# Kernel tuning notes

Measured on AMD Instinct MI355X. Metric: run time of the kernel, lower is better.

The kernel has to match this reference:

```python
"""Hybrid autoregressive decoder trunk of DEPTH layers. Each layer is one pre-RMSNorm mixer sub-layer in which two token mixers run in parallel on the same normalised input: (A) stick-breaking attention and (B) native sparse attention (compressed / selected / sliding-window branches). Each mixer output is multiplied by a SiLU gate path of its own width, projected up to D_MODEL, and the two are merged by per-channel sigmoid gates computed from the input. One output projection and a residual add follow.
Inputs: x (BATCH, SEQ, D_MODEL) float32; positions (BATCH, SEQ) int32; per-layer weights stacked on a leading DEPTH axis.
Output: (BATCH, SEQ, D_MODEL).
"""
import jax, jax.numpy as jnp
from jax import lax
import numpy as np

D_MODEL = 1024
BATCH = 16
SEQ = 2048
DEPTH = 4

HEAD_DIM = 64
SB_HEADS = 8
SB_WIDTH = SB_HEADS * HEAD_DIM
NSA_HEADS = 8
NSA_KV_HEADS = 2
NSA_GROUP = NSA_HEADS // NSA_KV_HEADS
NSA_WIDTH = NSA_HEADS * HEAD_DIM
NSA_KV_WIDTH = NSA_KV_HEADS * HEAD_DIM
NSA_BRANCHES = 3
CMP_LEN = 32
CMP_STRIDE = 16
CMP_HIDDEN = 256
SEL_BLOCK = 64
SEL_TOP_N = 8
WINDOW = 512
Q_BLOCK = 128
ROPE_THETA = 10000.0
NORM_EPS = 1e-6
FORCED_BONUS = 1e4
NEG_INF = -1e30

IN_SPLITS = (SB_WIDTH, SB_WIDTH, SB_WIDTH, SB_WIDTH,
             NSA_WIDTH,
             NSA_KV_WIDTH, NSA_KV_WIDTH,
             NSA_KV_WIDTH, NSA_KV_WIDTH,
             NSA_KV_WIDTH, NSA_KV_WIDTH,
             NSA_BRANCHES * NSA_HEADS,
             NSA_WIDTH,
             D_MODEL, D_MODEL)
N_IN = 4 * SB_WIDTH + NSA_WIDTH + 6 * NSA_KV_WIDTH + NSA_BRANCHES * NSA_HEADS + NSA_WIDTH + 2 * D_MODEL


def rms_norm(x, g):
    xf = x.astype(jnp.float32)
    y = xf * lax.rsqrt(jnp.mean(xf * xf, axis=-1, keepdims=True) + NORM_EPS)
    return (y * g.astype(jnp.float32)).astype(x.dtype)


def rope(x, pos):
    half = HEAD_DIM // 2
    inv_freq = ROPE_THETA ** (-jnp.arange(half, dtype=jnp.float32) / half)
    ang = pos.astype(jnp.float32)[:, None, :, None] * inv_freq
    cos, sin = jnp.cos(ang), jnp.sin(ang)
    xf = x.astype(jnp.float32)
    x1, x2 = xf[..., :half], xf[..., half:]
    return jnp.concatenate([x1 * cos - x2 * sin, x2 * cos + x1 * sin], axis=-1).astype(x.dtype)


def split_heads(t, n):
    b, l, _ = t.shape
    return t.reshape(b, l, n, HEAD_DIM).transpose(0, 2, 1, 3)


def merge_heads(t):
    b, n, l, d = t.shape
    return t.transpose(0, 2, 1, 3).reshape(b, l, n * d)


def masked_softmax(s, mask):
    return jax.nn.softmax(jnp.where(mask, s.astype(jnp.float32), NEG_INF), axis=-1)


def stick_breaking_attention(q, k, v):
    s_len = q.shape[2]
    scale = HEAD_DIM ** -0.5
    outs = []
    for i in range(s_len // Q_BLOCK):
        end = (i + 1) * Q_BLOCK
        qb = q[:, :, i * Q_BLOCK:end]
        kb, vb = k[:, :, :end], v[:, :, :end]
        z = jnp.einsum('bhqd,bhkd->bhqk', qb, kb).astype(jnp.float32) * scale
        t = i * Q_BLOCK + jnp.arange(Q_BLOCK)
        s = jnp.arange(end)
        mask = s[None, :] < t[:, None]
        log_1m = jnp.where(mask, jax.nn.log_sigmoid(-z), 0.0)
        between = lax.cumsum(log_1m, axis=3, reverse=True) - log_1m
        w = jnp.where(mask, jnp.exp(jax.nn.log_sigmoid(z) + between), 0.0)
        outs.append(jnp.einsum('bhqk,bhkd->bhqd', w.astype(vb.dtype), vb))
    return jnp.concatenate(outs, axis=2)


def compress_blocks(x, idx, pe, w1, b1, w2):
    blocks = x[:, :, idx] + pe
    flat = blocks.reshape(blocks.shape[:3] + (CMP_LEN * HEAD_DIM,))
    return jax.nn.silu(flat @ w1 + b1) @ w2


def nsa_attention(q, k_cmp, v_cmp, k_slc, v_slc, k_win, v_win, branch_gate, pos,
                  k_cmp_norm_g, cmp_pe, cmp_w1, cmp_b1, cmp_w2):
    b, _, s_len, _ = q.shape
    g_n, r_n = NSA_KV_HEADS, NSA_GROUP
    scale = HEAD_DIM ** -0.5
    t = jnp.arange(s_len)
    qg = q.reshape(b, g_n, r_n, s_len, HEAD_DIM)

    n_cmp = (s_len - CMP_LEN) // CMP_STRIDE + 1
    cmp_start = jnp.arange(n_cmp) * CMP_STRIDE
    idx = cmp_start[:, None] + jnp.arange(CMP_LEN)[None, :]
    kc = compress_blocks(k_cmp, idx, cmp_pe[0], cmp_w1[0], cmp_b1[0], cmp_w2[0])
    vc = compress_blocks(v_cmp, idx, cmp_pe[1], cmp_w1[1], cmp_b1[1], cmp_w2[1])
    kc = rope(rms_norm(kc, k_cmp_norm_g), jnp.mean(pos[:, idx].astype(jnp.float32), axis=-1))
    s_cmp = jnp.einsum('bgrqd,bgcd->bgrqc', qg, kc) * scale
    mask_c = (cmp_start + CMP_LEN - 1)[None, :] <= t[:, None]
    p_cmp = masked_softmax(s_cmp, mask_c) * jnp.any(mask_c, axis=-1)[:, None]
    o_cmp = jnp.einsum('bgrqc,bgcd->bgrqd', p_cmp.astype(vc.dtype), vc)

    n_sel = s_len // SEL_BLOCK
    top_n = min(SEL_TOP_N, n_sel)
    sel_start = jnp.arange(n_sel) * SEL_BLOCK
    overlap = ((cmp_start[:, None] < sel_start[None, :] + SEL_BLOCK)
               & (cmp_start[:, None] + CMP_LEN > sel_start[None, :])).astype(jnp.float32)
    imp = jnp.einsum('bgrqc,cj->bgqj', p_cmp, overlap)
    cur = t // SEL_BLOCK
    j = jnp.arange(n_sel)
    forced = (j[None, :] == 0) | (j[None, :] == cur[:, None]) | (j[None, :] == cur[:, None] - 1)
    imp = jnp.where(sel_start[None, :] <= t[:, None],
                    imp + jnp.where(forced, FORCED_BONUS, 0.0), NEG_INF)
    _, sel_idx = lax.top_k(imp, top_n)

    nb = s_len // Q_BLOCK
    q_blocks = qg.reshape(b, g_n, r_n, nb, Q_BLOCK, HEAD_DIM).transpose(3, 0, 1, 2, 4, 5)
    idx_blocks = sel_idx.reshape(b, g_n, nb, Q_BLOCK, top_n).transpose(2, 0, 1, 3, 4)
    pad = ((0, 0), (0, 0), (WINDOW, 0), (0, 0))
    kw_pad, vw_pad = jnp.pad(k_win, pad), jnp.pad(v_win, pad)
    gather = jax.vmap(jax.vmap(lambda arr, ii: arr[ii]))
    n_keys = top_n * SEL_BLOCK

    def block_step(args):
        qb, ib, i = args
        tq = i * Q_BLOCK + jnp.arange(Q_BLOCK)
        tok = (ib[..., None] * SEL_BLOCK + jnp.arange(SEL_BLOCK)).reshape(b, g_n, Q_BLOCK * n_keys)
        ks = gather(k_slc, tok).reshape(b, g_n, Q_BLOCK, n_keys, HEAD_DIM)
        vs = gather(v_slc, tok).reshape(b, g_n, Q_BLOCK, n_keys, HEAD_DIM)
        tok = tok.reshape(b, g_n, Q_BLOCK, n_keys)
        ss = jnp.einsum('bgrqd,bgqkd->bgrqk', qb, ks) * scale
        ps = masked_softmax(ss, (tok <= tq[:, None])[:, :, None])
        o_s = jnp.einsum('bgrqk,bgqkd->bgrqd', ps.astype(vs.dtype), vs)
        kw = lax.dynamic_slice_in_dim(kw_pad, i * Q_BLOCK, WINDOW + Q_BLOCK, axis=2)
        vw = lax.dynamic_slice_in_dim(vw_pad, i * Q_BLOCK, WINDOW + Q_BLOCK, axis=2)
        p = i * Q_BLOCK - WINDOW + jnp.arange(WINDOW + Q_BLOCK)
        mw = (p[None, :] <= tq[:, None]) & (p[None, :] > tq[:, None] - WINDOW) & (p[None, :] >= 0)
        sw = jnp.einsum('bgrqd,bgkd->bgrqk', qb, kw) * scale
        pw = masked_softmax(sw, mw)
        o_w = jnp.einsum('bgrqk,bgkd->bgrqd', pw.astype(vw.dtype), vw)
        return o_s, o_w

    o_slc, o_win = lax.map(block_step, (q_blocks, idx_blocks, jnp.arange(nb)))
    o_slc = o_slc.transpose(1, 2, 3, 0, 4, 5).reshape(b, g_n, r_n, s_len, HEAD_DIM)
    o_win = o_win.transpose(1, 2, 3, 0, 4, 5).reshape(b, g_n, r_n, s_len, HEAD_DIM)

    gates = jax.nn.sigmoid(branch_gate.astype(jnp.float32)).reshape(b, s_len, NSA_BRANCHES, g_n, r_n)
    gates = gates.transpose(2, 0, 3, 4, 1)[..., None]
    o = gates[0] * o_cmp + gates[1] * o_slc + gates[2] * o_win
    return o.transpose(0, 3, 1, 2, 4).reshape(b, s_len, NSA_WIDTH)


def hybrid_layer(x, pos, norm_g, w_in, q_norm_g, k_norm_g, cmp_pe, cmp_w1, cmp_b1, cmp_w2,
                 w_up_a, w_up_b, w_out):
    h = rms_norm(x, norm_g)
    proj = h @ w_in
    (sb_q, sb_k, sb_v, sb_z, n_q, n_kc, n_vc, n_ks, n_vs, n_kw, n_vw,
     n_gate, n_z, gate_a, gate_b) = jnp.split(proj, list(np.cumsum(IN_SPLITS)[:-1]), axis=-1)

    o_a = stick_breaking_attention(split_heads(sb_q, SB_HEADS), split_heads(sb_k, SB_HEADS),
                                   split_heads(sb_v, SB_HEADS))
    y_a = merge_heads(o_a) * jax.nn.silu(sb_z)

    q = rope(rms_norm(split_heads(n_q, NSA_HEADS), q_norm_g), pos)
    k_slc = rope(rms_norm(split_heads(n_ks, NSA_KV_HEADS), k_norm_g[1]), pos)
    k_win = rope(rms_norm(split_heads(n_kw, NSA_KV_HEADS), k_norm_g[2]), pos)
    o_b = nsa_attention(q, split_heads(n_kc, NSA_KV_HEADS), split_heads(n_vc, NSA_KV_HEADS),
                        k_slc, split_heads(n_vs, NSA_KV_HEADS),
                        k_win, split_heads(n_vw, NSA_KV_HEADS),
                        n_gate, pos, k_norm_g[0], cmp_pe, cmp_w1, cmp_b1, cmp_w2)
    y_b = o_b * jax.nn.silu(n_z)

    merged = jax.nn.sigmoid(gate_a) * (y_a @ w_up_a) + jax.nn.sigmoid(gate_b) * (y_b @ w_up_b)
    return (x + merged @ w_out).astype(x.dtype)


def setup_inputs(seed: int = 0) -> dict:
    key = jax.random.key(seed)
    ks = jax.random.split(key, 14)
    f32 = jnp.float32
    x = jax.random.normal(ks[0], (BATCH, SEQ, D_MODEL), f32)
    offsets = jax.random.randint(ks[1], (BATCH, 1), 0, SEQ, dtype=jnp.int32)
    positions = (jnp.arange(SEQ, dtype=jnp.int32)[None, :] + offsets).astype(jnp.int32)
    norm_g = 1.0 + 0.02 * jax.random.normal(ks[2], (DEPTH, D_MODEL), f32)
    w_in = jax.random.normal(ks[3], (DEPTH, D_MODEL, N_IN), f32) * D_MODEL ** -0.5
    q_norm_g = 1.0 + 0.02 * jax.random.normal(ks[4], (DEPTH, HEAD_DIM), f32)
    k_norm_g = 1.0 + 0.02 * jax.random.normal(ks[5], (DEPTH, NSA_BRANCHES, HEAD_DIM), f32)
    cmp_pe = 0.1 * jax.random.normal(ks[6], (DEPTH, 2, CMP_LEN, HEAD_DIM), f32)
    cmp_w1 = jax.random.normal(ks[7], (DEPTH, 2, CMP_LEN * HEAD_DIM, CMP_HIDDEN), f32) * (CMP_LEN * HEAD_DIM) ** -0.5
    cmp_b1 = 0.01 * jax.random.normal(ks[8], (DEPTH, 2, CMP_HIDDEN), f32)
    cmp_w2 = jax.random.normal(ks[9], (DEPTH, 2, CMP_HIDDEN, HEAD_DIM), f32) * CMP_HIDDEN ** -0.5
    w_up_a = jax.random.normal(ks[10], (DEPTH, SB_WIDTH, D_MODEL), f32) * SB_WIDTH ** -0.5
    w_up_b = jax.random.normal(ks[11], (DEPTH, NSA_WIDTH, D_MODEL), f32) * NSA_WIDTH ** -0.5
    w_out = jax.random.normal(ks[12], (DEPTH, D_MODEL, D_MODEL), f32) * D_MODEL ** -0.5
    return {'x': x, 'positions': positions, 'norm_g': norm_g, 'w_in': w_in,
            'q_norm_g': q_norm_g, 'k_norm_g': k_norm_g, 'cmp_pe': cmp_pe,
            'cmp_w1': cmp_w1, 'cmp_b1': cmp_b1, 'cmp_w2': cmp_w2,
            'w_up_a': w_up_a, 'w_up_b': w_up_b, 'w_out': w_out}


def reference(x, positions, norm_g, w_in, q_norm_g, k_norm_g, cmp_pe, cmp_w1, cmp_b1, cmp_w2,
              w_up_a, w_up_b, w_out):
    for layer in range(DEPTH):
        x = hybrid_layer(x, positions, norm_g[layer], w_in[layer], q_norm_g[layer], k_norm_g[layer],
                         cmp_pe[layer], cmp_w1[layer], cmp_b1[layer], cmp_w2[layer],
                         w_up_a[layer], w_up_b[layer], w_out[layer])
    return x
```

## Files before the change

kernel.hip:

```cpp
#include <hip/hip_runtime.h>
#include <hip/hip_cooperative_groups.h>
#include <cstdio>
#include <cstdint>
namespace cg = cooperative_groups;

typedef unsigned short bf16_t;
typedef short bf16x8 __attribute__((ext_vector_type(8)));
typedef float f32x4 __attribute__((ext_vector_type(4)));
typedef float f32x2 __attribute__((ext_vector_type(2)));
typedef unsigned u32x4 __attribute__((ext_vector_type(4)));
typedef unsigned u32x2 __attribute__((ext_vector_type(2)));
typedef __bf16 bf16x2_t __attribute__((ext_vector_type(2)));

#define DI __device__ __forceinline__
#define MFMA16(a, b, c) __builtin_amdgcn_mfma_f32_16x16x32_bf16((a), (b), (c), 0, 0, 0)

constexpr int D_MODEL = 1024, BATCH = 16, SEQ = 2048, DEPTH = 4, NTOK = BATCH * SEQ;
constexpr int N_IN = 5912, NP = 6144, NT_IN = 24;
constexpr int NTHR = 512;
constexpr int LDX = D_MODEL + 64;
constexpr int NCMP = 127;
constexpr float NORM_EPS = 1e-6f;

DI unsigned pk2(float lo, float hi) { f32x2 v = {lo, hi}; bf16x2_t b = __builtin_convertvector(v, bf16x2_t); return __builtin_bit_cast(unsigned, b); }
// ... 133 lines not shown
    __syncthreads();
  }
}

DI void zero_acc(f32x4 (&acc)[8][4]) {
#pragma unroll
  for (int i = 0; i < 8; ++i)
#pragma unroll
    for (int j = 0; j < 4; ++j) acc[i][j] = (f32x4){0.f, 0.f, 0.f, 0.f};
}

struct Slot { int xcd, slot; };
DI bool tile_order(const Slot sl, int it, int nN, int& mt, int& nt) {
  const int xcd = sl.xcd, slot = sl.slot, SL = gridDim.x >> 3;
  const int q = slot + it * SL, per = 8 * nN;
  if (q >= 2 * per) return false;
  const int mg = q / per, e = q - mg * per;
  nt = e >> 3; mt = xcd * 16 + mg * 8 + (e & 7);
  return true;
}

DI int inmap(int c) {
  if (c < 1024) return c;
  if (c < 1536) return c + 512;
  if (c < 2048) return c + 512;
  if (c < 2304) return c + 512;
  if (c < 2432) return c + 512;
  if (c < 2560) return c + 640;
  if (c < 3072) return c + 792;
  if (c < 4096) return c + 792;
  if (c < 5120) return c + 792;
  if (c < 5376) return c < 5144 ? c - 1792 : -1;
  if (c < 5888) return c - 4352;
  if (c < 6016) return c - 2944;
  return c - 2816;
}

DI void tr_tile(const float* __restrict__ src, int ld, int K, int k0, int n0, bool use_map, const float* __restrict__ scale, bf16_t* __restrict__ dst, int ldd, float* tile) {
  const int tid = my_tid();
  {
    const int nl = tid & 63, kk = tid >> 6;
    int n = n0 + nl; asm volatile("" : "+v"(n));
    const int sc = use_map ? inmap(n) : n;
#pragma unroll
    for (int r = 0; r < 8; ++r) {
      const int k = k0 + r * 8 + kk;
      float v = 0.f;
      if (sc >= 0) { v = src[(long)k * ld + sc]; if (scale) v *= scale[k]; }
      tile[(r * 8 + kk) * 65 + nl] = v;
    }
  }
  __syncthreads();
  {
    const int nl = tid >> 3, ks = tid & 7;
    unsigned o[4];
#pragma unroll
    for (int e = 0; e < 4; ++e) o[e] = pk2(tile[(ks * 8 + 2 * e) * 65 + nl], tile[(ks * 8 + 2 * e + 1) * 65 + nl]);
    *(u32x4*)(dst + (long)(n0 + nl) * ldd + k0 + ks * 8) = (u32x4){o[0], o[1], o[2], o[3]};
  }
  __syncthreads();
}

DI void tr_job(const float* src, int ld, int K, int N, bool use_map, const float* scale, bf16_t* dst, int ldd, float* tile) {
  const int nk = K >> 6, nn = N >> 6;
  for (int t = blockIdx.x; t < nk * nn; t += gridDim.x) tr_tile(src, ld, K, (t % nk) * 64, (t / nk) * 64, use_map, scale, dst, ldd, tile);
}

DI void convert_weights(const Params& p0, int l, unsigned char* lds, int which) {
  const Params p = relaunder(p0);
  float* tile = (float*)lds;
  if (which & 1) {
    tr_job(p.w_in + (long)l * D_MODEL * N_IN, N_IN, D_MODEL, NP, true, p.norm_g + l * D_MODEL, p.wt_in(), LDX, tile);
    for (int kv = 0; kv < 2; ++kv) {
      tr_job(p.cmp_w1 + (long)(l * 2 + kv) * 2048 * 256, 256, 2048, 256, false, nullptr, p.w1t() + (long)kv * 256 * 2048, 2048, tile);
      tr_job(p.cmp_w2 + (long)(l * 2 + kv) * 256 * 64, 64, 256, 64, false, nullptr, p.w2t() + (long)kv * 64 * 256, 256, tile);
    }
    tr_job(p.w_up_a + (long)l * 512 * 1024, 1024, 512, 1024, false, nullptr, p.wupa_t(), 512, tile);
    tr_job(p.w_up_b + (long)l * 512 * 1024, 1024, 512, 1024, false, nullptr, p.wupb_t(), 512, tile);
  }
  if (which & 2) tr_job(p.w_out + (long)l * 1024 * 1024, 1024, 1024, 1024, false, nullptr, p.wout_t(), 1024, tile);
}

DI void phase_prologue(const Params& p, unsigned char* lds) {
  const int tid = my_tid();
  convert_weights(p, 0, lds, 3);
  {
    const int lane = tid & 63;
    for (int wi = blockIdx.x * 8 + (tid >> 6); wi < DEPTH * 2 * 16 * 4; wi += gridDim.x * 8) {
      const int jq = wi & 3, kq = (wi >> 2) & 15, it = wi >> 6;
      const float* w1 = p.cmp_w1 + (long)it * 2048 * 256 + (long)kq * 128 * 256 + jq * 64 + lane; const float* pe = p.cmp_pe + (long)it * 2048 + kq * 128;
      float s0 = kq == 0 ? p.cmp_b1[it * 256 + jq * 64 + lane] : 0.f, s1 = 0.f, s2 = 0.f, s3 = 0.f;
#pragma unroll 4
      for (int k = 0; k < 128; k += 4) {
        s0 += pe[k] * w1[(long)k * 256]; s1 += pe[k + 1] * w1[(long)(k + 1) * 256]; s2 += pe[k + 2] * w1[(long)(k + 2) * 256]; s3 += pe[k + 3] * w1[(long)(k + 3) * 256];
      }
      p.b1eff()[(it * 16 + kq) * 256 + jq * 64 + lane] = (s0 + s1) + (s2 + s3);
    }
  }
  if (blockIdx.x == 1 && tid < DEPTH * 3) {
    const int l = tid / 3, br = tid % 3;
    float mq = 0.f, mk = 0.f;
    for (int d = 0; d < 64; ++d) { mq = fmaxf(mq, fabsf(p.q_norm_g[l * 64 + d])); mk = fmaxf(mk, fabsf(p.k_norm_g[(l * 3 + br) * 64 + d])); }
    p.mfix()[l * 4 + br] = 8.f * 1.44269504089f * mq * mk * 1.02f + 0.25f;
  }
  if (blockIdx.x == 0) { for (int i = tid; i < DEPTH * 64; i += NTHR) p.qng()[i] = p.q_norm_g[i]; for (int i = tid; i < DEPTH * 192; i += NTHR) p.kng()[i] = p.k_norm_g[i]; }
  const long gtid = (long)blockIdx.x * NTHR + tid, gn = (long)gridDim.x * NTHR;
  for (long i = gtid; i < (long)NTOK * 32; i += gn) {
    const int f = (int)(i & 31); const long tok = i >> 5;
    const float ang = (float)p.pos[tok] * inv_freq(f);
    float sn, cs; sincos_acc(ang, sn, cs);
    p.cosT()[i] = cs; p.sinT()[i] = sn;
  }
  for (long i = gtid; i < (long)BATCH * 128 * 32; i += gn) {
    const int f = (int)(i & 31); const int c = (int)((i >> 5) & 127); const int b = (int)(i >> 12);
    float cs = 1.f, sn = 0.f;
    if (c < NCMP) {
      float sum = 0.f;
      for (int k = 0; k < 32; ++k) sum += (float)p.pos[b * SEQ + c * 16 + k];
      const float ang = (sum * (1.f / 32.f)) * inv_freq(f);
      sincos_acc(ang, sn, cs);
    }
    p.cosC()[i] = cs; p.sinC()[i] = sn;
  }
  const int lane = tid & 63;
  for (long row = (long)blockIdx.x * 8 + (tid >> 6); row < NTOK; row += (long)gridDim.x * 8) {
    const float* xr = p.x_in + row * D_MODEL; bf16_t* xo = p.xb() + row * LDX;
    float ss = 0.f;
#pragma unroll
    for (int u = 0; u < 4; ++u) {
      const f32x4 v = *(const f32x4*)(xr + u * 256 + lane * 4);
      ss += v[0] * v[0] + v[1] * v[1] + v[2] * v[2] + v[3] * v[3];
      *(u32x2*)(xo + u * 256 + lane * 4) = (u32x2){pk2(v[0], v[1]), pk2(v[2], v[3])};
    }
#pragma unroll
    for (int o = 32; o >= 1; o >>= 1) ss += __shfl_xor(ss, o);
    if (lane < 8) p.part()[row * 16 + lane] = lane == 0 ? ss : 0.f;
  }
}

DI void phaseA_epilogue(const Params& p, int layer, int mt, int nt, const f32x4 (&acc)[8][4], const float* rs_s) {
  const int tid = my_tid(), lane = tid & 63, w = tid >> 6, wa = w >> 2, wb = w & 3, qi = lane & 15, quad = lane >> 4;
  if (nt >= 21) {
    bf16_t* dstb; int nh, head;
    if (nt < 23) { dstb = p.sbvt(); nh = 8; head = (nt - 21) * 4 + wb; } else if (wb < 2) { dstb = p.vst(); nh = 2; head = wb; } else { dstb = p.vwt(); nh = 2; head = wb - 2; }
    const int tok0 = mt * 256, b = tok0 >> 11, s0 = (tok0 & 2047) + wa * 128 + quad * 4;
#pragma unroll
    for (int i = 0; i < 8; ++i) {
      const int tl = wa * 128 + i * 16 + quad * 4;
      const float r0 = rs_s[tl], r1 = rs_s[tl + 1], r2 = rs_s[tl + 2], r3 = rs_s[tl + 3];
#pragma unroll
      for (int j = 0; j < 4; ++j) {
        const int d = j * 16 + qi;
        const f32x4 v = acc[i][j];
        bf16_t* dst = dstb + ((long)(b * nh + head) * 64 + d) * SEQ + s0 + i * 16;
        *(u32x2*)dst = (u32x2){pk2(v[0] * r0, v[1] * r1), pk2(v[2] * r2, v[3] * r3)};
      }
    }
    return;
  }
  const bool headtype = nt < 4 || (nt >= 6 && nt < 10);
#pragma unroll
  for (int j = 0; j < 4; ++j) {
    const int tl = wb * 64 + j * 16 + qi; const long tok = (long)mt * 256 + tl; const int b = (int)(tok >> 11), sq = (int)(tok & 2047);
    const float rs = rs_s[tl];
    if (headtype) {
#pragma unroll
      for (int ih = 0; ih < 2; ++ih) {
        const int hit = wa * 2 + ih;
        f32x4 v[4];
#pragma unroll
        for (int i = 0; i < 4; ++i) v[i] = acc[ih * 4 + i][j] * rs;
        bf16_t* dstb; int nh, head; const float* g = nullptr;
        if (nt < 2) { dstb = p.sbq(); nh = 8; head = nt * 4 + hit; }
        else if (nt < 4) { dstb = p.sbk(); nh = 8; head = (nt - 2) * 4 + hit; }
        else if (nt < 8) { dstb = p.nq(); nh = 8; head = (nt - 6) * 4 + hit; g = p.qng() + layer * 64; }
        else if (nt == 8) { dstb = hit < 2 ? p.kcr() : p.vcr(); nh = 2; head = hit & 1; }
        else { dstb = hit < 2 ? p.ks() : p.kw(); nh = 2; head = hit & 1; g = p.kng() + (layer * 3 + (hit < 2 ? 1 : 2)) * 64; }
        if (g) {
          float ss = 0.f;
#pragma unroll
          for (int i = 0; i < 4; ++i) ss += v[i][0] * v[i][0] + v[i][1] * v[i][1] + v[i][2] * v[i][2] + v[i][3] * v[i][3];
          ss += __shfl_xor(ss, 16); ss += __shfl_xor(ss, 32);
          const float rn = rsqrtf(ss * (1.f / 64.f) + NORM_EPS);
#pragma unroll
          for (int i = 0; i < 4; ++i) { const f32x4 gg = *(const f32x4*)(g + i * 16 + quad * 4); v[i] = v[i] * rn * gg; }
#pragma unroll
          for (int i = 0; i < 2; ++i) {
            const f32x4 cs = *(const f32x4*)(p.cosT() + tok * 32 + i * 16 + quad * 4), sn = *(const f32x4*)(p.sinT() + tok * 32 + i * 16 + quad * 4);
            const f32x4 x1 = v[i], x2 = v[i + 2];
            v[i] = x1 * cs - x2 * sn; v[i + 2] = x2 * cs + x1 * sn;
          }
        }
        bf16_t* dst = dstb + ((long)(b * nh + head) * SEQ + sq) * 64 + quad * 4;
#pragma unroll
        for (int i = 0; i < 4; ++i) *(u32x2*)(dst + i * 16) = (u32x2){pk2(v[i][0], v[i][1]), pk2(v[i][2], v[i][3])};
        asm volatile("" ::: "memory");
      }
    } else if (nt == 20) {
      if (wa == 0) {
#pragma unroll
        for (int i = 0; i < 2; ++i) {
          const int f = i * 16 + quad * 4;
          const f32x4 v = acc[i][j] * rs;
          if (f < 24) { const f32x4 o = {sigmoidf_(v[0]), sigmoidf_(v[1]), sigmoidf_(v[2]), sigmoidf_(v[3])}; *(f32x4*)(p.ngate() + tok * 32 + f) = o; }
        }
      }
    } else {
      bf16_t* dstb; int ldd, c0; bool sil;
      if (nt < 6) { dstb = p.sbz(); ldd = 512; c0 = (nt - 4) * 256; sil = true; }
      else if (nt < 12) { dstb = p.nz(); ldd = 512; c0 = (nt - 10) * 256; sil = true; }
      else if (nt < 16) { dstb = p.ga(); ldd = 1024; c0 = (nt - 12) * 256; sil = false; }
      else { dstb = p.gb(); ldd = 1024; c0 = (nt - 16) * 256; sil = false; }
      bf16_t* dst = dstb + tok * ldd + c0 + wa * 128 + quad * 4;
#pragma unroll
      for (int i = 0; i < 8; ++i) {
        const f32x4 v = acc[i][j] * rs;
        f32x4 o;
#pragma unroll
        for (int r = 0; r < 4; ++r) o[r] = sil ? siluf_(v[r]) : sigmoidf_(v[r]);
        *(u32x2*)(dst + i * 16) = (u32x2){pk2(o[0], o[1]), pk2(o[2], o[3])};
      }
    }
    asm volatile("" ::: "memory");
  }
}

DI void phaseA(const Params& p0, const Slot sl, int layer, unsigned char* lds, int fake = 0) {
  const Params p = relaunder(p0);
  bf16_t* gl = (bf16_t*)lds; float* rs_s = (float*)(lds + LDS_GEMM_BYTES);
  const bf16_t* Wt = p.wt_in();
  int mt, nt;
  for (int it = 0; tile_order(sl, it, NT_IN, mt, nt); ++it) {
    if (my_tid() < 256) {
      const float* pp = p.part() + ((long)mt * 256 + my_tid()) * 16;
      const f32x4 v0 = *(const f32x4*)pp, v1 = *(const f32x4*)(pp + 4);
      const float s = ((v0[0] + v0[1]) + (v0[2] + v0[3])) + ((v1[0] + v1[1]) + (v1[2] + v1[3]));
      rs_s[my_tid()] = rsqrtf(s * (1.f / 1024.f) + NORM_EPS);
    }
    const int mtl = fake == 3 ? 0 : (fake == 4 ? sl.xcd * 16 + (sl.slot & 7) : mt), ntl = fake == 3 ? 0 : (fake == 4 ? (sl.slot >> 3) : nt);
    const bf16_t* Xg = p.xb() + (long)mtl * 256 * LDX; const bf16_t* Wg = Wt + (long)ntl * 256 * LDX;
    f32x4 acc[8][4]; zero_acc(acc);
    const int kstep = (fake == 1 || fake == 2) ? 0 : 64;
    gemm_core(nt >= 21 ? Xg : Wg, LDX, nt >= 21 ? Wg : Xg, LDX, D_MODEL, gl, acc, kstep);
    if (!fake) phaseA_epilogue(p, layer, mt, nt, acc, rs_s);
    else if (acc[0][0][0] == 123.456f && acc[7][3][3] == 5.f) p.dummy()[0] = 1;
    __syncthreads();
  }
}

DI void compress_partial(const Params& p, int ci, unsigned char* lds) {
  bf16_t* gl = (bf16_t*)lds;
  const int split = ci & 3, item = ci >> 2, kv = item & 1, pair = item >> 1;
  const bf16_t* src = (kv ? p.vcr() : p.kcr()) + (long)pair * 256 * 1024 + split * 512;
  const bf16_t* W1 = p.w1t() + (long)kv * 256 * 2048 + split * 512;
  f32x4 acc[8][4]; zero_acc(acc);
  gemm_core(W1, 2048, src, 1024, 512, gl, acc);
  const int tid = my_tid(), lane = tid & 63, w = tid >> 6, wa = w >> 2, wb = w & 3, qi = lane & 15, quad = lane >> 4;
  float* dst = p.hpre() + ((long)(split * 32 + item) * 256) * 256;
#pragma unroll
  for (int i = 0; i < 8; ++i)
#pragma unroll
    for (int j = 0; j < 4; ++j) *(f32x4*)(dst + (long)(wb * 64 + j * 16 + qi) * 256 + wa * 128 + i * 16 + quad * 4) = acc[i][j];
}

DI void phaseB2(const Params& p0, int layer, unsigned char* lds) {
  const Params p = relaunder(p0);
  const int tid = my_tid(), lane = tid & 63, w = tid >> 6, qi = lane & 15, quad = lane >> 4;
  float* bias_s = (float*)lds;
  {
    const float* b1 = p.b1eff() + (long)(layer * 2 + (tid >> 8)) * 16 * 256 + (tid & 255);
    float sacc = 0.f;
#pragma unroll
    for (int kq = 0; kq < 16; ++kq) sacc += b1[kq * 256];
    bias_s[tid] = sacc;
  }
  __syncthreads();
  const int wi = blockIdx.x * 2 + w;
  if (w < 2 && wi < 32 * 16) {
    const int item = wi >> 4, r16 = wi & 15, kv = item & 1, pair = item >> 1;
    const int row = r16 * 16 + qi;
    const bf16_t* W2 = p.w2t() + (long)kv * 64 * 256;
    const float* hp = p.hpre() + ((long)item * 256 + row) * 256 + quad * 8;
    f32x4 o[4];
#pragma unroll
    for (int dt = 0; dt < 4; ++dt) o[dt] = (f32x4){0.f, 0.f, 0.f, 0.f};
#pragma unroll 1
    for (int ksx = 0; ksx < 8; ++ksx) {
      f32x4 h0 = *(const f32x4*)(bias_s + kv * 256 + ksx * 32 + quad * 8), h1 = *(const f32x4*)(bias_s + kv * 256 + ksx * 32 + quad * 8 + 4);
#pragma unroll
      for (int sp = 0; sp < 4; ++sp) { const float* q = hp + (long)sp * 32 * 256 * 256 + ksx * 32; h0 += *(const f32x4*)q; h1 += *(const f32x4*)(q + 4); }
      const bf16x8 hf = mk8((u32x4){pk2(siluf_(h0[0]), siluf_(h0[1])), pk2(siluf_(h0[2]), siluf_(h0[3])), pk2(siluf_(h1[0]), siluf_(h1[1])), pk2(siluf_(h1[2]), siluf_(h1[3]))});
#pragma unroll
      for (int dt = 0; dt < 4; ++dt) {
        const bf16x8 wf = ld8(W2 + (long)(dt * 16 + qi) * 256 + ksx * 32 + quad * 8);
        o[dt] = kv ? MFMA16(hf, wf, o[dt]) : MFMA16(wf, hf, o[dt]);
      }
    }
    const int bg = pair * 2 + (r16 >> 3);
    if (kv == 0) {
      const float* g = p.kng() + (layer * 3 + 0) * 64;
      const int b = bg >> 1, c = (r16 & 7) * 16 + qi;
      float ss = 0.f;
#pragma unroll
      for (int dt = 0; dt < 4; ++dt) ss += o[dt][0] * o[dt][0] + o[dt][1] * o[dt][1] + o[dt][2] * o[dt][2] + o[dt][3] * o[dt][3];
      ss += __shfl_xor(ss, 16); ss += __shfl_xor(ss, 32);
      const float rn = rsqrtf(ss * (1.f / 64.f) + NORM_EPS);
#pragma unroll
      for (int dt = 0; dt < 4; ++dt) { const f32x4 gg = *(const f32x4*)(g + dt * 16 + quad * 4); o[dt] = o[dt] * rn * gg; }
#pragma unroll
      for (int dt = 0; dt < 2; ++dt) {
        const long ti = ((long)b * 128 + c) * 32 + dt * 16 + quad * 4;
        const f32x4 cs = *(const f32x4*)(p.cosC() + ti), sn = *(const f32x4*)(p.sinC() + ti);
        const f32x4 x1 = o[dt], x2 = o[dt + 2];
        o[dt] = x1 * cs - x2 * sn; o[dt + 2] = x2 * cs + x1 * sn;
      }
      bf16_t* dst = p.kc() + ((long)bg * 128 + c) * 64 + quad * 4;
#pragma unroll
      for (int dt = 0; dt < 4; ++dt) {
        u32x2 ov = (u32x2){pk2(o[dt][0], o[dt][1]), pk2(o[dt][2], o[dt][3])};
        if (c >= NCMP) ov = (u32x2){0u, 0u};
        *(u32x2*)(dst + dt * 16) = ov;
      }
    } else {
#pragma unroll
      for (int dt = 0; dt < 4; ++dt) {
        const int c0 = (r16 & 7) * 16 + quad * 4;
        f32x4 v = o[dt];
        if (c0 + 3 >= NCMP) v[3] = 0.f;
        *(u32x2*)(p.vct() + ((long)bg * 64 + dt * 16 + qi) * 128 + c0) = (u32x2){pk2(v[0], v[1]), pk2(v[2], v[3])};
      }
    }
  }
  __syncthreads();
}

struct SbFrag { bf16x8 k[2][2]; bf16x8 v[4]; };
DI void sb_load(SbFrag& f, const bf16_t* __restrict__ kp0, const bf16_t* __restrict__ vp0, int kb) {
#pragma unroll
  for (int a = 0; a < 2; ++a) { f.k[a][0] = ld8(kp0 + (long)(kb + 4 * a) * 64); f.k[a][1] = ld8(kp0 + (long)(kb + 4 * a) * 64 + 32); }
#pragma unroll
  for (int dt = 0; dt < 4; ++dt) f.v[dt] = ld8(vp0 + (long)dt * 16 * SEQ + kb);
}
DI bool sb_chunk(const SbFrag& f, int kb, int t, int quad, const bf16x8 (&qf)[2], f32x4 (&o)[4], float& carry) {
  f32x4 s[2];
#pragma unroll
  for (int a = 0; a < 2; ++a) {
    s[a] = MFMA16(f.k[a][0], qf[0], ((f32x4){0.f, 0.f, 0.f, 0.f}));
    s[a] = MFMA16(f.k[a][1], qf[1], s[a]);
  }
  float L[8], ls[8]; bool val[8];
  float tot = 0.f;
#pragma unroll
  for (int idx = 0; idx < 8; ++idx) {
    const float z = s[idx >> 2][idx & 3] * 0.125f;
    const int key = kb + 8 * quad + idx;
    val[idx] = key < t;
    const float sp = fmaxf(z, 0.f) + __logf(1.f + __expf(-fabsf(z)));
    L[idx] = val[idx] ? -sp : 0.f;
    ls[idx] = z - sp;
    tot += L[idx];
  }
  const float a1 = __shfl_xor(tot, 16), a2 = __shfl_xor(tot, 32), a3 = __shfl_xor(a1, 32);
  const float higher = ((quad ^ 1) > quad ? a1 : 0.f) + ((quad ^ 2) > quad ? a2 : 0.f) + ((quad ^ 3) > quad ? a3 : 0.f);
  float run = carry + higher;
  float wv[8];
#pragma unroll
  for (int idx = 7; idx >= 0; --idx) {
    wv[idx] = val[idx] ? __expf(ls[idx] + run) : 0.f;
    run += L[idx];
  }
  carry += (tot + a1) + (a2 + a3);
  const bf16x8 pf = mk8((u32x4){pk2(wv[0], wv[1]), pk2(wv[2], wv[3]), pk2(wv[4], wv[5]), pk2(wv[6], wv[7])});
#pragma unroll
  for (int dt = 0; dt < 4; ++dt) o[dt] = MFMA16(f.v[dt], pf, o[dt]);
  return __all(carry < -110.f);
}

DI void sb_attn_wave(const Params& p, int b, int h, int t0, bf16_t* ybase) {
  const int lane = my_tid() & 63, qi = lane & 15, quad = lane >> 4;
  const bf16_t* Q = p.sbq() + (long)(b * 8 + h) * SEQ * 64;
  const bf16_t* K = p.sbk() + (long)(b * 8 + h) * SEQ * 64;
  const bf16_t* Vt = p.sbvt() + (long)(b * 8 + h) * 64 * SEQ;
  const int t = t0 + qi;
  bf16x8 qf[2];
  qf[0] = ld8(Q + (long)t * 64 + quad * 8); qf[1] = ld8(Q + (long)t * 64 + 32 + quad * 8);
  f32x4 o[4];
#pragma unroll
  for (int dt = 0; dt < 4; ++dt) o[dt] = (f32x4){0.f, 0.f, 0.f, 0.f};
  float carry = 0.f;
  const int krow = 8 * (qi >> 2) + (qi & 3);
  const bf16_t* kp0 = K + (long)krow * 64 + quad * 8;
  const bf16_t* vp0 = Vt + (long)qi * SEQ + 8 * quad;
  int kb = t0 & ~31;
  SbFrag f0, f1, f2;
  sb_load(f0, kp0, vp0, kb); sb_load(f1, kp0, vp0, max(kb - 32, 0));
  while (true) {
    sb_load(f2, kp0, vp0, max(kb - 64, 0));
    if (sb_chunk(f0, kb, t, quad, qf, o, carry) || kb < 32) break;
    sb_load(f0, kp0, vp0, max(kb - 96, 0));
    if (sb_chunk(f1, kb - 32, t, quad, qf, o, carry) || kb < 64) break;
    sb_load(f1, kp0, vp0, max(kb - 128, 0));
    if (sb_chunk(f2, kb - 64, t, quad, qf, o, carry) || kb < 96) break;
    kb -= 96;
  }
  const long zo = ((long)b * SEQ + t) * 512 + h * 64 + quad * 4;
  const bf16_t* zp = p.sbz() + zo; bf16_t* yp = ybase + zo;
#pragma unroll
  for (int dt = 0; dt < 4; ++dt) {
    const u32x2 zz = *(const u32x2*)(zp + dt * 16);
    *(u32x2*)(yp + dt * 16) = (u32x2){pk2(o[dt][0] * bflo(zz[0]), o[dt][1] * bfhi(zz[0])), pk2(o[dt][2] * bflo(zz[1]), o[dt][3] * bfhi(zz[1]))};
  }
}

DI void phaseB(const Params& p0, int layer, unsigned char* lds, bool probe) {
  const int NITEM = 128 + BATCH * 8 * 16;
  for (int it = blockIdx.x; it < NITEM; it += gridDim.x) {
    const Params p = relaunder(p0);
    if (it < 128) { compress_partial(p, it, lds); continue; }
    const int i = it - 128, qt = 15 - (i >> 7), bh = i & 127;
    sb_attn_wave(p, bh >> 3, bh & 7, qt * 128 + (my_tid() >> 6) * 16, probe ? p.dummy() : p.sbz());
  }
}

constexpr int NSA_LO_BYTES = 8 * 8192;
constexpr int NSA_KROW = 144, NSA_VROW = 80;
constexpr int NSA_SLOT = 32 * NSA_KROW + 64 * NSA_VROW;
constexpr int NSA_SLOT0 = NSA_LO_BYTES, NSA_BLIST = NSA_SLOT0 + 2 * NSA_SLOT, NSA_UMW = NSA_BLIST + 64 * 4;

struct KVFrag { bf16x8 k[2][2]; bf16x8 v[4]; };
DI void nsa_ldsfrag(KVFrag& f, const unsigned char* slot, int qi, int quad) {
  const int krow = 8 * (qi >> 2) + (qi & 3);
#pragma unroll
  for (int a = 0; a < 2; ++a) { const unsigned char* kp = slot + (krow + 4 * a) * NSA_KROW + quad * 16; f.k[a][0] = mk8(*(const u32x4*)kp); f.k[a][1] = mk8(*(const u32x4*)(kp + 64)); }
#pragma unroll
  for (int dt = 0; dt < 4; ++dt) f.v[dt] = mk8(*(const u32x4*)(slot + 32 * NSA_KROW + (dt * 16 + qi) * NSA_VROW + quad * 16));
}
template <int MODE>
DI void nsa_chunk(const KVFrag& f, int kb, int t, bool selbit, const bf16x8 (&qf)[4][2], f32x4 (&O)[4][4], float (&m)[4], float (&l)[4], int quad, bool online) {
  const float SC = 0.125f * 1.44269504089f;
  bool val[8];
#pragma unroll
  for (int idx = 0; idx < 8; ++idx) {
    const int key = kb + 8 * quad + idx;
    val[idx] = MODE == 0 ? (selbit && key <= t) : (key <= t && key > t - 512);
  }
#pragma unroll
  for (int hh = 0; hh < 4; ++hh) {
    f32x4 s[2];
#pragma unroll
    for (int a = 0; a < 2; ++a) { s[a] = MFMA16(f.k[a][0], qf[hh][0], ((f32x4){0.f, 0.f, 0.f, 0.f})); s[a] = MFMA16(f.k[a][1], qf[hh][1], s[a]); }
    float mn = m[hh];
    if (online) {
      float cm = -1e30f;
#pragma unroll
      for (int idx = 0; idx < 8; ++idx) if (val[idx]) cm = fmaxf(cm, s[idx >> 2][idx & 3] * SC);
      cm = fmaxf(cm, __shfl_xor(cm, 16)); cm = fmaxf(cm, __shfl_xor(cm, 32));
      mn = fmaxf(mn, cm);
      const float alpha = __builtin_amdgcn_exp2f(m[hh] - mn);
      m[hh] = mn; l[hh] *= alpha;
#pragma unroll
      for (int dt = 0; dt < 4; ++dt) O[hh][dt] = O[hh][dt] * alpha;
    }
    float pv[8]; float ps = 0.f;
#pragma unroll
    for (int idx = 0; idx < 8; ++idx) { pv[idx] = val[idx] ? __builtin_amdgcn_exp2f(fmaf(s[idx >> 2][idx & 3], SC, -mn)) : 0.f; ps += pv[idx]; }
    l[hh] += ps;
    const bf16x8 pf = mk8((u32x4){pk2(pv[0], pv[1]), pk2(pv[2], pv[3]), pk2(pv[4], pv[5]), pk2(pv[6], pv[7])});
#pragma unroll
    for (int dt = 0; dt < 4; ++dt) O[hh][dt] = MFMA16(f.v[dt], pf, O[hh][dt]);
  }
}

template <int MODE>
DI void nsa_branch(const bf16_t* __restrict__ Kb, const bf16_t* __restrict__ Vtb, unsigned char* lds, int nb, int t, int cur, unsigned selmask, unsigned umall,
                   const bf16x8 (&qf)[4][2], f32x4 (&O)[4][4], float (&m)[4], float (&l)[4], bool online) {
  const int tid = my_tid(), lane = tid & 63, qi = lane & 15, quad = lane >> 4;
  const int* blist = (const int*)(lds + NSA_BLIST);
  const bool isv = tid >= 256;
  const int t2 = tid & 255;
  const bf16_t* gsrc = isv ? Vtb + (long)(t2 >> 2) * SEQ + (t2 & 3) * 8 : Kb + (long)(t2 >> 3) * 64 + (t2 & 7) * 8;
  const long gmul = isv ? 1 : 64;
  const int ldst = isv ? 32 * NSA_KROW + (t2 >> 2) * NSA_VROW + (t2 & 3) * 16 : (t2 >> 3) * NSA_KROW + (t2 & 7) * 16;
  unsigned char* slot0 = lds + NSA_SLOT0; unsigned char* slot1 = slot0 + NSA_SLOT;
  const int N = 2 * nb;
  auto kbof = [&](int n) { return blist[n >> 1] * 64 + (n & 1) * 32; };
  u32x4 ra = *(const u32x4*)(gsrc + (long)kbof(0) * gmul), rb = *(const u32x4*)(gsrc + (long)kbof(1) * gmul);
  *(u32x4*)(slot0 + ldst) = ra;
  __syncthreads();
#pragma unroll 1
  for (int n = 0; n < N; n += 2) {
    const int j = blist[n >> 1];
    const bool won = MODE == 0 ? ((umall >> j) & 1u) != 0 : (j >= cur - 8 && j <= cur);
    const bool bit = (selmask >> j) & 1u;
    ra = *(const u32x4*)(gsrc + (long)kbof(min(n + 2, N - 2)) * gmul);
    if (won) { KVFrag f; nsa_ldsfrag(f, slot0, qi, quad); nsa_chunk<MODE>(f, j * 64, t, bit, qf, O, m, l, quad, online); }
    *(u32x4*)(slot1 + ldst) = rb;
    __syncthreads();
    rb = *(const u32x4*)(gsrc + (long)kbof(min(n + 3, N - 1)) * gmul);
    if (won) { KVFrag f; nsa_ldsfrag(f, slot1, qi, quad); nsa_chunk<MODE>(f, j * 64 + 32, t, bit, qf, O, m, l, quad, online); }
    *(u32x4*)(slot0 + ldst) = ra;
    __syncthreads();
  }
}

template <bool LAST>
DI void nsa_finish(u32x2* lo, f32x4 (&O)[4][4], float (&m)[4], float (&l)[4], const float (&gate)[4], const bf16_t* zp, bf16_t* yp, float minit) {
#pragma unroll
  for (int hh = 0; hh < 4; ++hh) {
    float lt = l[hh]; lt += __shfl_xor(lt, 16); lt += __shfl_xor(lt, 32);
    const float f = lt > 0.f ? gate[hh] / lt : 0.f;
#pragma unroll
    for (int dt = 0; dt < 4; ++dt) {
      const u32x2 a = lo[(hh * 4 + dt) * 64];
      const f32x4 v = (f32x4){bflo(a[0]), bfhi(a[0]), bflo(a[1]), bfhi(a[1])} + O[hh][dt] * f;
      if (LAST) {
        const u32x2 zz = *(const u32x2*)(zp + hh * 64 + dt * 16);
        *(u32x2*)(yp + hh * 64 + dt * 16) = (u32x2){pk2(v[0] * bflo(zz[0]), v[1] * bfhi(zz[0])), pk2(v[2] * bflo(zz[1]), v[3] * bfhi(zz[1]))};
      } else {
        lo[(hh * 4 + dt) * 64] = (u32x2){pk2(v[0], v[1]), pk2(v[2], v[3])};
        O[hh][dt] = (f32x4){0.f, 0.f, 0.f, 0.f};
      }
    }
    m[hh] = minit; l[hh] = 0.f;
  }
}

DI void nsa_wave(const Params& p, int layer, int b, int g, int t0, unsigned char* lds, bf16_t* ybase) {
  const int lane = my_tid() & 63, qi = lane & 15, quad = lane >> 4;
  const int t = t0 + qi, cur = t0 >> 6;
  const long tok = (long)b * SEQ + t;
  const int bg = b * 2 + g;
  u32x2* lo = (u32x2*)lds + (my_tid() >> 6) * 1024 + lane;

  const float mf_c = p.mfix()[layer * 4 + 0], mf_s = p.mfix()[layer * 4 + 1], mf_w = p.mfix()[layer * 4 + 2];
  const bool on_c = mf_c > 60.f, on_s = mf_s > 60.f, on_w = mf_w > 60.f;
  const float SC = 0.125f * 1.44269504089f;
  const bf16_t* Kc = p.kc() + (long)bg * 128 * 64;
  const bf16_t* Vc = p.vct() + (long)bg * 64 * 128;
  f32x4 ph[8];
#pragma unroll
  for (int kt = 0; kt < 8; ++kt) ph[kt] = (f32x4){0.f, 0.f, 0.f, 0.f};
#pragma unroll 1
  for (int hh = 0; hh < 4; ++hh) {
    const bf16_t* qp0 = p.nq() + ((long)(b * 8 + g * 4 + hh) * SEQ + t) * 64 + quad * 8;
    const bf16x8 q0 = ld8(qp0), q1 = ld8(qp0 + 32); const float gt = p.ngate()[tok * 32 + g * 4 + hh];
    f32x4 sc[8];
    float mx = on_c ? -1e30f : mf_c;
#pragma unroll
    for (int kt = 0; kt < 8; ++kt) {
      const bf16_t* kp = Kc + (long)(kt * 16 + qi) * 64 + quad * 8;
      sc[kt] = MFMA16(ld8(kp), q0, ((f32x4){0.f, 0.f, 0.f, 0.f}));
      sc[kt] = MFMA16(ld8(kp + 32), q1, sc[kt]);
      sc[kt] = sc[kt] * SC;
    }
    if (on_c) {
#pragma unroll
      for (int kt = 0; kt < 8; ++kt)
#pragma unroll
        for (int r = 0; r < 4; ++r) { const int c = kt * 16 + quad * 4 + r; if (c < NCMP && 16 * c + 31 <= t) mx = fmaxf(mx, sc[kt][r]); }
      mx = fmaxf(mx, __shfl_xor(mx, 16)); mx = fmaxf(mx, __shfl_xor(mx, 32));
    }
    float sum = 0.f;
#pragma unroll
    for (int kt = 0; kt < 8; ++kt)
#pragma unroll
      for (int r = 0; r < 4; ++r) {
        const int c = kt * 16 + quad * 4 + r;
        const float e = (c < NCMP && 16 * c + 31 <= t) ? __builtin_amdgcn_exp2f(sc[kt][r] - mx) : 0.f;
        sc[kt][r] = e; sum += e;
      }
    sum += __shfl_xor(sum, 16); sum += __shfl_xor(sum, 32);
    const float inv = sum > 0.f ? 1.f / sum : 0.f;
#pragma unroll
    for (int kt = 0; kt < 8; ++kt) { sc[kt] = sc[kt] * inv; ph[kt] += sc[kt]; }
    f32x4 oc[4];
#pragma unroll
    for (int dt = 0; dt < 4; ++dt) oc[dt] = (f32x4){0.f, 0.f, 0.f, 0.f};
#pragma unroll
    for (int mm = 0; mm < 4; ++mm) {
      const bf16x8 pf = mk8((u32x4){pk2(sc[2 * mm][0], sc[2 * mm][1]), pk2(sc[2 * mm][2], sc[2 * mm][3]), pk2(sc[2 * mm + 1][0], sc[2 * mm + 1][1]), pk2(sc[2 * mm + 1][2], sc[2 * mm + 1][3])});
#pragma unroll
      for (int dt = 0; dt < 4; ++dt) {
        const bf16_t* vp = Vc + (long)(dt * 16 + qi) * 128 + 32 * mm + quad * 4;
        const u32x2 lo = *(const u32x2*)vp, hi = *(const u32x2*)(vp + 16);
        oc[dt] = MFMA16(mk8((u32x4){lo[0], lo[1], hi[0], hi[1]}), pf, oc[dt]);
      }
    }
#pragma unroll
    for (int dt = 0; dt < 4; ++dt) { const f32x4 v = oc[dt] * gt; lo[(hh * 4 + dt) * 64] = (u32x2){pk2(v[0], v[1]), pk2(v[2], v[3])}; }
  }
  float imp[8];
  {
    float rot[8];
#pragma unroll
    for (int kt = 0; kt < 8; ++kt) rot[kt] = __shfl(ph[kt][3], (lane + 48) & 63);
#pragma unroll
    for (int kt = 0; kt < 8; ++kt) {
      const float extra = quad > 0 ? rot[kt] : (kt > 0 ? rot[kt > 0 ? kt - 1 : 0] : 0.f);
      const float v = (ph[kt][0] + ph[kt][1]) + (ph[kt][2] + ph[kt][3]) + extra;
      const int j = 4 * kt + quad;
      const bool forced = j == 0 || j == cur || j == cur - 1;
      imp[kt] = j <= cur ? v + (forced ? 1e4f : 0.f) : -1e30f;
    }
  }
  unsigned selmask = 0;
  {
    int rank[8];
#pragma unroll
    for (int kt = 0; kt < 8; ++kt) rank[kt] = 0;
#pragma unroll 1
    for (int q2 = 0; q2 < 4; ++q2)
#pragma unroll
      for (int k2 = 0; k2 < 8; ++k2) {
        const float ov = __shfl(imp[k2], qi + 16 * q2);
#pragma unroll
        for (int kt = 0; kt < 8; ++kt) {
          const bool before = k2 < kt || (k2 == kt && q2 < quad);
          rank[kt] += (ov > imp[kt] || (ov == imp[kt] && before)) ? 1 : 0;
        }
      }
#pragma unroll
    for (int kt = 0; kt < 8; ++kt) if (rank[kt] < 8 && 4 * kt + quad <= cur) selmask |= 1u << (4 * kt + quad);
    selmask |= __shfl_xor(selmask, 16); selmask |= __shfl_xor(selmask, 32);
  }

  unsigned umall = selmask;
  umall |= __shfl_xor(umall, 1); umall |= __shfl_xor(umall, 2); umall |= __shfl_xor(umall, 4); umall |= __shfl_xor(umall, 8);
  umall = __builtin_amdgcn_readfirstlane(umall);
  const int wv = my_tid() >> 6;
  unsigned* umw = (unsigned*)(lds + NSA_UMW); int* blist = (int*)(lds + NSA_BLIST);
  if (lane == 0) umw[wv] = umall;
  bf16x8 qf[4][2];
#pragma unroll
  for (int hh = 0; hh < 4; ++hh) {
// ... 190 lines not shown
```

Measured before the change: 5.619 ms.

## Tile transposed V by 32-key blocks and process two query tiles per wave

Stores the transposed V tensors in 32-token blocks ([block][d][32]) so that each per-chunk V fragment load is contiguous, and updates the stick-breaking and NSA readers to match. Each stick-breaking wave now handles 32 queries as two 16-row tiles that share one set of K/V fragment loads, halving the number of work items. It also adds a mask-free path for fully-causal chunks and switches softplus/exp to the native base-2 intrinsics with prescaled logits. The early-exit threshold changes to -160, and the larger per-wave tile raises register pressure and may reduce load balance across items.

New measurement: 5.479 ms. -2.5%, faster.

```diff
diff --git a/kernel.hip b/kernel.hip
--- a/kernel.hip
+++ b/kernel.hip
@@ -309,7 +309,8 @@
       for (int j = 0; j < 4; ++j) {
         const int d = j * 16 + qi;
         const f32x4 v = acc[i][j];
-        bf16_t* dst = dstb + ((long)(b * nh + head) * 64 + d) * SEQ + s0 + i * 16;
+        const int sq = s0 + i * 16;
+        bf16_t* dst = dstb + (long)(b * nh + head) * 64 * SEQ + (long)(sq >> 5) * 2048 + d * 32 + (sq & 31);
         *(u32x2*)dst = (u32x2){pk2(v[0] * r0, v[1] * r1), pk2(v[2] * r2, v[3] * r3)};
       }
     }
@@ -496,9 +497,10 @@
 #pragma unroll
   for (int a = 0; a < 2; ++a) { f.k[a][0] = ld8(kp0 + (long)(kb + 4 * a) * 64); f.k[a][1] = ld8(kp0 + (long)(kb + 4 * a) * 64 + 32); }
 #pragma unroll
-  for (int dt = 0; dt < 4; ++dt) f.v[dt] = ld8(vp0 + (long)dt * 16 * SEQ + kb);
-}
-DI bool sb_chunk(const SbFrag& f, int kb, int t, int quad, const bf16x8 (&qf)[2], f32x4 (&o)[4], float& carry) {
+  for (int dt = 0; dt < 4; ++dt) f.v[dt] = ld8(vp0 + (long)kb * 64 + dt * 16 * 32);
+}
+template <bool FULL>
+DI void sb_chunk(const SbFrag& f, int kb, int t, int quad, const bf16x8 (&qf)[2], f32x4 (&o)[4], float& carry) {
   f32x4 s[2];
 #pragma unroll
   for (int a = 0; a < 2; ++a) {
@@ -509,10 +511,9 @@
   float tot = 0.f;
 #pragma unroll
   for (int idx = 0; idx < 8; ++idx) {
-    const float z = s[idx >> 2][idx & 3] * 0.125f;
-    const int key = kb + 8 * quad + idx;
-    val[idx] = key < t;
-    const float sp = fmaxf(z, 0.f) + __logf(1.f + __expf(-fabsf(z)));
+    const float z = s[idx >> 2][idx & 3] * (0.125f * 1.44269504089f);
+    val[idx] = FULL ? true : (kb + 8 * quad + idx < t);
+    const float sp = fmaxf(z, 0.f) + __builtin_amdgcn_logf(1.f + __builtin_amdgcn_exp2f(-fabsf(z)));
     L[idx] = val[idx] ? -sp : 0.f;
     ls[idx] = z - sp;
     tot += L[idx];
@@ -523,14 +524,14 @@
   float wv[8];
 #pragma unroll
   for (int idx = 7; idx >= 0; --idx) {
-    wv[idx] = val[idx] ? __expf(ls[idx] + run) : 0.f;
+    const float e = __builtin_amdgcn_exp2f(ls[idx] + run);
+    wv[idx] = val[idx] ? e : 0.f;
     run += L[idx];
   }
   carry += (tot + a1) + (a2 + a3);
   const bf16x8 pf = mk8((u32x4){pk2(wv[0], wv[1]), pk2(wv[2], wv[3]), pk2(wv[4], wv[5]), pk2(wv[6], wv[7])});
 #pragma unroll
   for (int dt = 0; dt < 4; ++dt) o[dt] = MFMA16(f.v[dt], pf, o[dt]);
-  return __all(carry < -110.f);
 }
 
 DI void sb_attn_wave(const Params& p, int b, int h, int t0, bf16_t* ybase) {
@@ -538,44 +539,51 @@
   const bf16_t* Q = p.sbq() + (long)(b * 8 + h) * SEQ * 64;
   const bf16_t* K = p.sbk() + (long)(b * 8 + h) * SEQ * 64;
   const bf16_t* Vt = p.sbvt() + (long)(b * 8 + h) * 64 * SEQ;
-  const int t = t0 + qi;
-  bf16x8 qf[2];
-  qf[0] = ld8(Q + (long)t * 64 + quad * 8); qf[1] = ld8(Q + (long)t * 64 + 32 + quad * 8);
-  f32x4 o[4];
-#pragma unroll
-  for (int dt = 0; dt < 4; ++dt) o[dt] = (f32x4){0.f, 0.f, 0.f, 0.f};
-  float carry = 0.f;
+  const int tA = t0 + qi, tB = t0 + 16 + qi;
+  bf16x8 qa[2], qb[2];
+  qa[0] = ld8(Q + (long)tA * 64 + quad * 8); qa[1] = ld8(Q + (long)tA * 64 + 32 + quad * 8);
+  qb[0] = ld8(Q + (long)tB * 64 + quad * 8); qb[1] = ld8(Q + (long)tB * 64 + 32 + quad * 8);
+  f32x4 oa[4], ob[4];
+#pragma unroll
+  for (int dt = 0; dt < 4; ++dt) { oa[dt] = (f32x4){0.f, 0.f, 0.f, 0.f}; ob[dt] = oa[dt]; }
+  float ca = 0.f, cb = 0.f;
   const int krow = 8 * (qi >> 2) + (qi & 3);
   const bf16_t* kp0 = K + (long)krow * 64 + quad * 8;
-  const bf16_t* vp0 = Vt + (long)qi * SEQ + 8 * quad;
-  int kb = t0 & ~31;
+  const bf16_t* vp0 = Vt + qi * 32 + 8 * quad;
+  int kb = t0;
   SbFrag f0, f1, f2;
   sb_load(f0, kp0, vp0, kb); sb_load(f1, kp0, vp0, max(kb - 32, 0));
+#define SB_STEP(F, KB) (((KB) + 32 <= t0) ? (sb_chunk<true>(F, KB, tA, quad, qa, oa, ca), sb_chunk<true>(F, KB, tB, quad, qb, ob, cb)) : (sb_chunk<false>(F, KB, tA, quad, qa, oa, ca), sb_chunk<false>(F, KB, tB, quad, qb, ob, cb)), __all(ca < -160.f && cb < -160.f))
   while (true) {
     sb_load(f2, kp0, vp0, max(kb - 64, 0));
-    if (sb_chunk(f0, kb, t, quad, qf, o, carry) || kb < 32) break;
+    if (SB_STEP(f0, kb) || kb < 32) break;
     sb_load(f0, kp0, vp0, max(kb - 96, 0));
-    if (sb_chunk(f1, kb - 32, t, quad, qf, o, carry) || kb < 64) break;
+    if (SB_STEP(f1, kb - 32) || kb < 64) break;
     sb_load(f1, kp0, vp0, max(kb - 128, 0));
-    if (sb_chunk(f2, kb - 64, t, quad, qf, o, carry) || kb < 96) break;
+    if (SB_STEP(f2, kb - 64) || kb < 96) break;
     kb -= 96;
   }
-  const long zo = ((long)b * SEQ + t) * 512 + h * 64 + quad * 4;
-  const bf16_t* zp = p.sbz() + zo; bf16_t* yp = ybase + zo;
-#pragma unroll
-  for (int dt = 0; dt < 4; ++dt) {
-    const u32x2 zz = *(const u32x2*)(zp + dt * 16);
-    *(u32x2*)(yp + dt * 16) = (u32x2){pk2(o[dt][0] * bflo(zz[0]), o[dt][1] * bfhi(zz[0])), pk2(o[dt][2] * bflo(zz[1]), o[dt][3] * bfhi(zz[1]))};
+#undef SB_STEP
+#pragma unroll
+  for (int half = 0; half < 2; ++half) {
+    const long zo = ((long)b * SEQ + (half ? tB : tA)) * 512 + h * 64 + quad * 4;
+    const bf16_t* zp = p.sbz() + zo; bf16_t* yp = ybase + zo;
+#pragma unroll
+    for (int dt = 0; dt < 4; ++dt) {
+      const f32x4 o = half ? ob[dt] : oa[dt];
+      const u32x2 zz = *(const u32x2*)(zp + dt * 16);
+      *(u32x2*)(yp + dt * 16) = (u32x2){pk2(o[0] * bflo(zz[0]), o[1] * bfhi(zz[0])), pk2(o[2] * bflo(zz[1]), o[3] * bfhi(zz[1]))};
+    }
   }
 }
 
 DI void phaseB(const Params& p0, int layer, unsigned char* lds, bool probe) {
-  const int NITEM = 128 + BATCH * 8 * 16;
+  const int NITEM = 128 + BATCH * 8 * 8;
   for (int it = blockIdx.x; it < NITEM; it += gridDim.x) {
     const Params p = relaunder(p0);
     if (it < 128) { compress_partial(p, it, lds); continue; }
-    const int i = it - 128, qt = 15 - (i >> 7), bh = i & 127;
-    sb_attn_wave(p, bh >> 3, bh & 7, qt * 128 + (my_tid() >> 6) * 16, probe ? p.dummy() : p.sbz());
+    const int i = it - 128, qt = 7 - (i >> 7), bh = i & 127;
+    sb_attn_wave(p, bh >> 3, bh & 7, qt * 256 + (my_tid() >> 6) * 32, probe ? p.dummy() : p.sbz());
   }
 }
 
@@ -635,8 +643,8 @@
   const int* blist = (const int*)(lds + NSA_BLIST);
   const bool isv = tid >= 256;
   const int t2 = tid & 255;
-  const bf16_t* gsrc = isv ? Vtb + (long)(t2 >> 2) * SEQ + (t2 & 3) * 8 : Kb + (long)(t2 >> 3) * 64 + (t2 & 7) * 8;
-  const long gmul = isv ? 1 : 64;
+  const bf16_t* gsrc = isv ? Vtb + (t2 >> 2) * 32 + (t2 & 3) * 8 : Kb + (long)(t2 >> 3) * 64 + (t2 & 7) * 8;
+  const long gmul = 64;
   const int ldst = isv ? 32 * NSA_KROW + (t2 >> 2) * NSA_VROW + (t2 & 3) * 16 : (t2 >> 3) * NSA_KROW + (t2 & 7) * 16;
   unsigned char* slot0 = lds + NSA_SLOT0; unsigned char* slot1 = slot0 + NSA_SLOT;
   const int N = 2 * nb;
```
